# Kernel tuning notes

Measured on AMD Instinct MI355X. Metric: run time of the kernel, lower is better.

The kernel has to match this reference:

```python
"""Hybrid decoder trunk: DEPTH layers of parallel head groups (Hymba-style).

Each layer (sandwich RMSNorm around both sub-layers):
  h = RMSNorm(x); p = h @ W_in (one combined projection, columns partitioned into
  differential-attention q/k/v, GLA q/k/v/output-gate and GLA low-rank gate factor)
  y = concat[DiffAttn(p_da), GLA(p_gla)] @ W_out;  x = x + RMSNorm(y)
  h = RMSNorm(x); y = W_down(silu(a) * u), [a, u] = causal dwconv3(h @ W_up);  x = x + RMSNorm(y)
16 learned meta tokens are prepended before layer 0 and dropped at the end.

Inputs: x (BATCH, SEQ, D_MODEL) float32 plus per-layer stacked parameters.
Output: (BATCH, SEQ, D_MODEL).
"""
import math
import jax, jax.numpy as jnp
from jax import lax
import numpy as np

D_MODEL = 2048
BATCH = 4
SEQ = 2048
DEPTH = 4

N_META = 16
D_MIX = D_MODEL
DA_HEADS = 8
DA_HEAD_DIM = 64
DA_WIDTH = DA_HEADS * 2 * DA_HEAD_DIM
GLA_HEADS = 4
GLA_WIDTH = D_MIX - DA_WIDTH
GLA_HEAD_V = GLA_WIDTH // GLA_HEADS
GLA_KEY_WIDTH = GLA_WIDTH // 2
GLA_HEAD_K = GLA_KEY_WIDTH // GLA_HEADS
GLA_GATE_RANK = 16
GLA_GATE_NORM = 16.0
GLA_CHUNK = 64
Q_BLOCK = 128
D_FF = 5632
CONV_W = 3
EPS = 1e-6
IN_SPLITS = (DA_WIDTH, DA_WIDTH, DA_WIDTH, GLA_KEY_WIDTH, GLA_KEY_WIDTH, GLA_WIDTH, GLA_WIDTH, GLA_GATE_RANK)
IN_COLS = sum(IN_SPLITS)


def rmsnorm(x, g):
    xf = x.astype(jnp.float32)
    y = xf * lax.rsqrt(jnp.mean(xf * xf, axis=-1, keepdims=True) + EPS) * g.astype(jnp.float32)
    return y.astype(x.dtype)


def split_cols(p):
    idx = np.cumsum(IN_SPLITS)[:-1].tolist()
    return jnp.split(p, idx, axis=-1)


def diff_attention(q, k, v, lam, subln_g, lam_init):
    """Causal differential attention, NoPE. q,k,v: (B, L, DA_WIDTH) -> (B, L, DA_WIDTH)."""
    dtype = q.dtype
    B, L, _ = q.shape
    Lp = -(-L // Q_BLOCK) * Q_BLOCK
    nb = Lp // Q_BLOCK
    pad = ((0, 0), (0, Lp - L), (0, 0))
    q = jnp.pad(q.astype(jnp.float32), pad).reshape(B, Lp, DA_HEADS, 2, DA_HEAD_DIM).transpose(0, 2, 3, 1, 4)
    k = jnp.pad(k.astype(jnp.float32), pad).reshape(B, Lp, DA_HEADS, 2, DA_HEAD_DIM).transpose(0, 2, 3, 1, 4)
    v = jnp.pad(v.astype(jnp.float32), pad).reshape(B, Lp, DA_HEADS, 2 * DA_HEAD_DIM).transpose(0, 2, 1, 3)
    q_blocks = q.reshape(B, DA_HEADS, 2, nb, Q_BLOCK, DA_HEAD_DIM).transpose(3, 0, 1, 2, 4, 5)
    kpos = jnp.arange(Lp)
    scale = DA_HEAD_DIM ** -0.5

    def block(args):
        qb, blk = args
        s = jnp.einsum('bhcqd,bhckd->bhcqk', qb, k) * scale
        qpos = blk * Q_BLOCK + jnp.arange(Q_BLOCK)
        mask = kpos[None, :] <= qpos[:, None]
        s = jnp.where(mask, s, -jnp.inf)
        p = jax.nn.softmax(s, axis=-1)
        p_diff = p[:, :, 0] - lam * p[:, :, 1]
        return jnp.einsum('bhqk,bhke->bhqe', p_diff, v)

    o = lax.map(block, (q_blocks, jnp.arange(nb)))
    o = o.transpose(1, 0, 3, 2, 4).reshape(B, Lp, DA_HEADS, 2 * DA_HEAD_DIM)[:, :L]
    o = rmsnorm(o, subln_g) * (1.0 - lam_init)
    return o.reshape(B, L, DA_WIDTH).astype(dtype)


def gla(q, k, v, g_out, gate_lr, w2, b2, norm_g):
    """Chunked gated linear attention. q,k: (B,L,GLA_KEY_WIDTH), v,g_out: (B,L,GLA_WIDTH),
    gate_lr: (B,L,GLA_GATE_RANK). Returns (B, L, GLA_WIDTH)."""
    dtype = v.dtype
    B, L, _ = v.shape
    f32 = jnp.float32
    gk = jax.nn.log_sigmoid(gate_lr.astype(f32) @ w2.astype(f32) + b2.astype(f32)) / GLA_GATE_NORM
    P = GLA_CHUNK - N_META
    T = P + L
    N = T // GLA_CHUNK
    pad = ((0, 0), (P, 0), (0, 0))

    def chunks(t, hd):
        t = jnp.pad(t.astype(f32), pad).reshape(B, N, GLA_CHUNK, GLA_HEADS, hd)
        return t.transpose(0, 3, 1, 2, 4)

    qc = chunks(q, GLA_HEAD_K) * (GLA_HEAD_K ** -0.5)
    kc = chunks(k, GLA_HEAD_K)
    vc = chunks(v, GLA_HEAD_V)
    gc = chunks(gk, GLA_HEAD_K)
    b = jnp.cumsum(gc, axis=3)
    q_in = qc * jnp.exp(b)
    k_in = kc * jnp.exp(-b)
    A = jnp.einsum('bhnid,bhnjd->bhnij', q_in, k_in)
    tril = jnp.tril(jnp.ones((GLA_CHUNK, GLA_CHUNK), dtype=bool))
    A = jnp.where(tril, A, 0.0)
    o_intra = jnp.einsum('bhnij,bhnjv->bhniv', A, vc)
    b_last = b[:, :, :, -1:, :]
    chunk_kv = jnp.einsum('bhncd,bhncv->bhndv', kc * jnp.exp(b_last - b), vc)
    decay = jnp.exp(b_last[:, :, :, 0, :])

    def step(S, inp):
        dec, kv = inp
        return dec[..., None] * S + kv, S

    S0 = jnp.zeros((B, GLA_HEADS, GLA_HEAD_K, GLA_HEAD_V), f32)
    _, S_prev = lax.scan(step, S0, (jnp.moveaxis(decay, 2, 0), jnp.moveaxis(chunk_kv, 2, 0)))
    S_prev = jnp.moveaxis(S_prev, 0, 2)
    o_inter = jnp.einsum('bhncd,bhndv->bhncv', q_in, S_prev)
    o = (o_intra + o_inter).transpose(0, 2, 3, 1, 4).reshape(B, T, GLA_HEADS, GLA_HEAD_V)[:, P:]
    o = rmsnorm(o, norm_g).reshape(B, L, GLA_WIDTH)
    return (o * jax.nn.silu(g_out.astype(f32))).astype(dtype)


def conv_ffn(h, w_up, conv_w, conv_b, w_down):
    """Gated MLP with causal depthwise conv (width 3) between up-projection and activation."""
    L = h.shape[1]
    u = h @ w_up
    up = jnp.pad(u, ((0, 0), (CONV_W - 1, 0), (0, 0)))
    uc = conv_b + sum(conv_w[i] * up[:, i:i + L] for i in range(CONV_W))
    a, val = jnp.split(uc, 2, axis=-1)
    return (jax.nn.silu(a) * val) @ w_down


def setup_inputs(seed: int = 0) -> dict:
    key = jax.random.key(seed)
    ks = jax.random.split(key, 20)
    f32 = jnp.float32

    def nrm(k, shape, scale):
        return jax.random.normal(k, shape, f32) * scale

    def gain(k, shape):
        return 1.0 + 0.05 * jax.random.normal(k, shape, f32)

    return {
        "x": nrm(ks[0], (BATCH, SEQ, D_MODEL), 1.0),
        "meta_tokens": nrm(ks[1], (N_META, D_MODEL), 1.0),
        "pre_mix_g": gain(ks[2], (DEPTH, D_MODEL)),
        "w_in": nrm(ks[3], (DEPTH, D_MODEL, IN_COLS), D_MODEL ** -0.5),
        "da_lambda": nrm(ks[4], (DEPTH, 4, DA_HEAD_DIM), 0.1),
        "da_subln_g": gain(ks[5], (DEPTH, 2 * DA_HEAD_DIM)),
        "gla_gate_w2": nrm(ks[6], (DEPTH, GLA_GATE_RANK, GLA_KEY_WIDTH), GLA_GATE_RANK ** -0.5),
        "gla_gate_b": nrm(ks[7], (DEPTH, GLA_KEY_WIDTH), 0.01),
        "gla_norm_g": gain(ks[8], (DEPTH, GLA_HEAD_V)),
        "w_out": nrm(ks[9], (DEPTH, D_MIX, D_MODEL), D_MIX ** -0.5),
        "post_mix_g": gain(ks[10], (DEPTH, D_MODEL)),
        "pre_ffn_g": gain(ks[11], (DEPTH, D_MODEL)),
        "w_up": nrm(ks[12], (DEPTH, D_MODEL, 2 * D_FF), D_MODEL ** -0.5),
        "conv_w": nrm(ks[13], (DEPTH, CONV_W, 2 * D_FF), CONV_W ** -0.5),
        "conv_b": nrm(ks[14], (DEPTH, 2 * D_FF), 0.01),
        "w_down": nrm(ks[15], (DEPTH, D_FF, D_MODEL), D_FF ** -0.5),
        "post_ffn_g": gain(ks[16], (DEPTH, D_MODEL)),
    }


def reference(x, meta_tokens, pre_mix_g, w_in, da_lambda, da_subln_g, gla_gate_w2, gla_gate_b,
              gla_norm_g, w_out, post_mix_g, pre_ffn_g, w_up, conv_w, conv_b, w_down, post_ffn_g):
    B = x.shape[0]
    meta = jnp.broadcast_to(meta_tokens.astype(x.dtype)[None], (B, N_META, D_MODEL))
    h_res = jnp.concatenate([meta, x], axis=1)
    for l in range(DEPTH):
        lam_init = 0.8 - 0.6 * math.exp(-0.3 * l)
        h = rmsnorm(h_res, pre_mix_g[l])
        q_da, k_da, v_da, q_g, k_g, v_g, g_g, lr_g = split_cols(h @ w_in[l])
        lamv = da_lambda[l].astype(jnp.float32)
        lam = jnp.exp(jnp.sum(lamv[0] * lamv[1])) - jnp.exp(jnp.sum(lamv[2] * lamv[3])) + lam_init
        o_da = diff_attention(q_da, k_da, v_da, lam, da_subln_g[l], lam_init)
        o_gla = gla(q_g, k_g, v_g, g_g, lr_g, gla_gate_w2[l], gla_gate_b[l], gla_norm_g[l])
        y = jnp.concatenate([o_da, o_gla], axis=-1) @ w_out[l]
        h_res = h_res + rmsnorm(y, post_mix_g[l])
        h = rmsnorm(h_res, pre_ffn_g[l])
        y = conv_ffn(h, w_up[l], conv_w[l], conv_b[l], w_down[l])
        h_res = h_res + rmsnorm(y, post_ffn_g[l])
    return h_res[:, N_META:]
```

## Files before the change

kernel.hip:

```cpp
#include <hip/hip_runtime.h>
#include <hip/hip_cooperative_groups.h>
#include <cstdio>
#include <cstdint>
namespace cg = cooperative_groups;
#define MULTI_LAUNCH 0

namespace pg8 {
#define PG8_LAS __attribute__((address_space(3)))
typedef unsigned short bf16_t;
typedef short bf16x8 __attribute__((ext_vector_type(8)));
typedef float f32x4 __attribute__((ext_vector_type(4)));
typedef unsigned u32x4 __attribute__((ext_vector_type(4)));
constexpr int BM = 256, BK = 64, HALF = 128, HTB = HALF * BK * 2  , STAGE_BYTES = 8 * HTB, NXCD = 8, WGM = 8;

__host__ __device__ __forceinline__ int lds_byte(int r, int c) { const int st = (r >> 4) * 2 + (c >> 5), rr = r & 15, cc = c & 31, ob = rr * 64 + cc * 2; return st * 1024 + (ob ^ (((ob >> 9) & 1) << 5)); }
__host__ __device__ __forceinline__ void stage_rc(int b, int& R, int& C) { const int st = b / 1024, sb = b % 1024, swz = sb ^ (((sb >> 9) & 1) << 5); R = (st >> 1) * 16 + swz / 64; C = (st & 1) * 32 + (swz % 64) / 2; }
__host__ __device__ __forceinline__ int perm32(int rho) { const int n = rho >> 4, i = rho & 15; return 8 * (i >> 2) + 4 * n + (i & 3); }

struct Unit { int pm, pn, koff; };
struct Gemm { const bf16_t* A; const bf16_t* Bt; int M, N, K, ld; };

struct StaticOrder {
    int nM, nN, nwg, G, c;
    __host__ __device__ void init(int M, int N, int G_, int c_) { nM = M / BM; nN = N / BM; nwg = nM * nN; G = G_; c = c_; }
    __host__ __device__ bool next(int i, Unit& u) const {
        const long L = (long)i * G + c; if (L >= nwg) return false;
        int wgid = (int)L; { const int q = nwg / NXCD, r = nwg % NXCD, xcd = wgid % NXCD, off = wgid / NXCD; wgid = (xcd < r ? xcd * (q + 1) : r * (q + 1) + (xcd - r) * q) + off; }
        const int nig = WGM * nN, gid = wgid / nig, fm = gid * WGM, gsz = (nM - fm) < WGM ? (nM - fm) : WGM;
        u.pm = fm + ((wgid % nig) % gsz); u.pn = (wgid % nig) / gsz; u.koff = 0; return true;
    }
    __device__ __forceinline__ void a_ready(const Unit&) const {}
    __device__ __forceinline__ void done(const Unit&) const {}
};
__device__ __forceinline__ unsigned cvt_pk_bf16(float lo, float hi) { unsigned r; asm volatile("v_cvt_pk_bf16_f32 %0, %1, %2" : "=v"(r) : "v"(lo), "v"(hi)); return r; }

struct EpiF32 {
    static constexpr bool PERM = false, AFTER_DRAIN = false;
    float* O; int ldc;
    __device__ __forceinline__ void operator()(const f32x4 (&acc)[2][2][4][2], const Unit& u, int wr, int wc, int fr, int fq) const {
        const int row0 = u.pm * BM + wr * 64 + fr, col0 = u.pn * BM + wc * 32 + 4 * fq;
#pragma unroll
        for (int ai = 0; ai < 2; ++ai)
#pragma unroll
            for (int m = 0; m < 4; ++m) { float* rowp = O + (size_t)(row0 + ai * HALF + m * 16) * ldc + col0;
#pragma unroll
                for (int bj = 0; bj < 2; ++bj)
#pragma unroll
                    for (int n = 0; n < 2; ++n) *(f32x4*)(rowp + bj * HALF + n * 16) = acc[ai][bj][m][n]; }
    }
};
struct EpiB16 {
    static constexpr bool PERM = true, AFTER_DRAIN = false;
// ... 41 lines not shown
        }
    }
};


struct EpiPart {
    static constexpr bool PERM = false, AFTER_DRAIN = false;
    float* O; int ldc; int kpiece;
    __device__ __forceinline__ void operator()(const f32x4 (&acc)[2][2][4][2], const Unit& u, int wr, int wc, int fr, int fq) const {
        const int row0 = wr * 64 + fr, col0 = u.pn * BM + wc * 32 + 4 * fq;
        float* base = O + (size_t)(u.koff / kpiece) * 256 * ldc;
#pragma unroll
        for (int ai = 0; ai < 2; ++ai)
#pragma unroll
            for (int m = 0; m < 4; ++m) { float* rowp = base + (size_t)(row0 + ai * HALF + m * 16) * ldc + col0;
#pragma unroll
                for (int bj = 0; bj < 2; ++bj)
#pragma unroll
                    for (int n = 0; n < 2; ++n) *(f32x4*)(rowp + bj * HALF + n * 16) = acc[ai][bj][m][n]; }
    }
};
struct FullOrder32 {
    int G, c;
    __device__ bool next(int i, Unit& u) const { const int L = c + i * G; if (L >= 256) return false; const int x = L & 7, off = L >> 3; u.pm = 4 * x + (off >> 3); u.pn = off & 7; u.koff = 0; return true; }
    __device__ __forceinline__ void a_ready(const Unit&) const {}
    __device__ __forceinline__ void done(const Unit&) const {}
};
struct SplitOrder32 {
    int G, c, nsplit, kpiece;
    __device__ bool next(int i, Unit& u) const { const int q = c + i * G; if (q >= 8 * nsplit) return false; u.pm = 32; u.pn = q & 7; u.koff = (q >> 3) * kpiece; return true; }
    __device__ __forceinline__ void a_ready(const Unit&) const {}
    __device__ __forceinline__ void done(const Unit&) const {}
};
template <class Epi, class Sched, bool ALIGN_EPI = false, bool SP2 = false>
__device__ __forceinline__ void gemm_phase(PG8_LAS unsigned char* lds, const Gemm g, const Sched& S, const Epi& E) {
    int tid_ = threadIdx.x; asm volatile("" : "+v"(tid_));
    const int tid = tid_, wid = __builtin_amdgcn_readfirstlane(tid >> 6), lane = tid & 63, wr = wid >> 2, wc = wid & 3, fr = lane & 15, fq = lane >> 4;
    const int K = g.K, nt = K / BK, LD = g.ld ? g.ld : g.K;
    unsigned voffA[2], voffB[2];
#pragma unroll
    for (int i = 0; i < 2; ++i) { int R, C; stage_rc(tid * 16 + i * 8192, R, C); const int Rb = Epi::PERM ? ((R & ~31) + perm32(R & 31)) : R;
        voffA[i] = (unsigned)(R * LD + C) * 2u; voffB[i] = (unsigned)(Rb * LD + C) * 2u; }
    const size_t kstep = (size_t)(BK * 2);
    const size_t hstep = (size_t)HALF * LD * 2;
    const size_t tstep = 2 * hstep;
    const unsigned ldsw = (unsigned)wid * 1024u;
    const int aoff = lds_byte(wr * 64 + fr, fq * 8), boff = lds_byte(wc * 32 + fr, fq * 8);
#define PG8_SA(b, h) (((b) * 2 + (h)) * HTB)
#define PG8_SB(b, h) ((4 + (b) * 2 + (h)) * HTB)
#define PG8_STAGE(bufoff, gbase, voff) do { _Pragma("unroll") for (int _i = 0; _i < 2; ++_i) \
        __builtin_amdgcn_global_load_lds((const unsigned*)((const char*)(gbase) + (voff)[_i]), (PG8_LAS unsigned*)(lds + (bufoff) + ldsw + _i * 8192), 16, 0, 0); } while (0)
#define PG8_LDA(dst, b, h) do { _Pragma("unroll") for (int m = 0; m < 4; ++m) _Pragma("unroll") for (int k = 0; k < 2; ++k) dst[m][k] = *(const PG8_LAS bf16x8*)(lds + PG8_SA(b, h) + aoff + m * 2048 + k * 1024); } while (0)
#define PG8_LDB(dst, b, h) do { _Pragma("unroll") for (int n = 0; n < 2; ++n) _Pragma("unroll") for (int k = 0; k < 2; ++k) dst[n][k] = *(const PG8_LAS bf16x8*)(lds + PG8_SB(b, h) + boff + n * 2048 + k * 1024); } while (0)
#define PG8_MMA(ai, bj, At, Bt) do { __builtin_amdgcn_s_setprio(1); _Pragma("unroll") for (int m = 0; m < 4; ++m) _Pragma("unroll") for (int n = 0; n < 2; ++n) _Pragma("unroll") for (int k = 0; k < 2; ++k) \
        acc[ai][bj][m][n] = __builtin_amdgcn_mfma_f32_16x16x32_bf16(Bt[n][k], At[m][k], acc[ai][bj][m][n], 0, 0, 0); __builtin_amdgcn_s_setprio(0); } while (0)
#define PG8_WAIT_V(n) asm volatile("s_waitcnt vmcnt(" #n ")" ::: "memory")
#define PG8_WAIT_L(n) asm volatile("s_waitcnt lgkmcnt(" #n ")" ::: "memory")
#define PG8_BAR __builtin_amdgcn_s_barrier()
#define PG8_SCHED __builtin_amdgcn_sched_barrier(0)
    Unit cur, nxt; int ui = 0;
    if (!S.next(0, cur)) return;
    f32x4 acc[2][2][4][2];
#pragma unroll
    for (int a = 0; a < 2; ++a)
#pragma unroll
        for (int b = 0; b < 2; ++b)
#pragma unroll
            for (int m = 0; m < 4; ++m)
#pragma unroll
                for (int n = 0; n < 2; ++n) acc[a][b][m][n] = (f32x4){0.f, 0.f, 0.f, 0.f};
    bf16x8 At[4][2], B0[2][2], B1[2][2];
    const char* cA = (const char*)g.A + (size_t)cur.pm * tstep + (size_t)cur.koff * 2; const char* cB = (const char*)g.Bt + (size_t)cur.pn * tstep + (size_t)cur.koff * 2;
    S.a_ready(cur);
    if constexpr (SP2) {
        PG8_STAGE(PG8_SB(0, 0), cB, voffB); PG8_STAGE(PG8_SB(0, 1), cB + hstep, voffB); PG8_STAGE(PG8_SA(0, 0), cA, voffA); PG8_STAGE(PG8_SA(0, 1), cA + hstep, voffA);
        if (wr == 1) PG8_BAR;
        PG8_WAIT_V(2); PG8_BAR;
        PG8_STAGE(PG8_SB(1, 0), cB + kstep, voffB); PG8_STAGE(PG8_SA(1, 0), cA + kstep, voffA); PG8_STAGE(PG8_SB(1, 1), cB + hstep + kstep, voffB);
        PG8_WAIT_V(6); PG8_BAR;
    } else {
        PG8_STAGE(PG8_SB(0, 0), cB, voffB); PG8_STAGE(PG8_SA(0, 0), cA, voffA); PG8_STAGE(PG8_SB(0, 1), cB + hstep, voffB); PG8_STAGE(PG8_SA(0, 1), cA + hstep, voffA);
        if (wr == 1) PG8_BAR;
        PG8_WAIT_V(4); PG8_BAR;
        PG8_STAGE(PG8_SB(1, 0), cB + kstep, voffB); PG8_STAGE(PG8_SA(1, 0), cA + kstep, voffA); PG8_STAGE(PG8_SB(1, 1), cB + hstep + kstep, voffB);
        PG8_WAIT_V(6); PG8_BAR;
    }
    for (;;) {
        const bool has_next = S.next(ui + 1, nxt);
        const char* nA = has_next ? (const char*)g.A + (size_t)nxt.pm * tstep + (size_t)nxt.koff * 2 : cA; const char* nB = has_next ? (const char*)g.Bt + (size_t)nxt.pn * tstep + (size_t)nxt.koff * 2 : cB;
        for (int t = 0; t < nt; t += 2) {
            const bool last = (t == nt - 2);
            const char* a1 = cA + (size_t)(t + 1) * kstep;
            const char* a2 = last ? nA : cA + (size_t)(t + 2) * kstep; const char* b2 = last ? nB : cB + (size_t)(t + 2) * kstep;
            const char* a3 = a2 + kstep; const char* b3 = b2 + kstep;
            if (last && has_next) S.a_ready(nxt);
            if constexpr (SP2) {
            PG8_LDB(B0, 0, 0); PG8_LDB(B1, 0, 1); PG8_SCHED; PG8_LDA(At, 0, 0); PG8_STAGE(PG8_SA(1, 1), a1 + hstep, voffA);
            PG8_WAIT_V(8); PG8_WAIT_L(0); PG8_BAR; PG8_MMA(0, 0, At, B0); PG8_MMA(0, 1, At, B1); PG8_BAR; PG8_SCHED;
            PG8_LDA(At, 0, 1); PG8_STAGE(PG8_SB(0, 0), b2, voffB); PG8_STAGE(PG8_SB(0, 1), b2 + hstep, voffB); PG8_STAGE(PG8_SA(0, 0), a2, voffA);
            PG8_WAIT_V(8); PG8_WAIT_L(0); PG8_BAR; PG8_MMA(1, 0, At, B0); PG8_MMA(1, 1, At, B1); PG8_BAR; PG8_SCHED;
            PG8_LDB(B0, 1, 0); PG8_LDB(B1, 1, 1); PG8_SCHED; PG8_LDA(At, 1, 0); PG8_STAGE(PG8_SA(0, 1), a2 + hstep, voffA);
            PG8_WAIT_V(8); PG8_WAIT_L(0); PG8_BAR; PG8_MMA(0, 0, At, B0); PG8_MMA(0, 1, At, B1); PG8_BAR; PG8_SCHED;
            PG8_LDA(At, 1, 1); PG8_STAGE(PG8_SB(1, 0), b3, voffB); PG8_STAGE(PG8_SB(1, 1), b3 + hstep, voffB); PG8_STAGE(PG8_SA(1, 0), a3, voffA);
            PG8_WAIT_V(8); PG8_WAIT_L(0); PG8_BAR; PG8_MMA(1, 0, At, B0); PG8_MMA(1, 1, At, B1); PG8_BAR; PG8_SCHED;
            } else {
            PG8_LDB(B0, 0, 0); PG8_SCHED; PG8_LDA(At, 0, 0); PG8_STAGE(PG8_SA(1, 1), a1 + hstep, voffA);
            PG8_WAIT_L(8); PG8_BAR; PG8_WAIT_L(0); PG8_MMA(0, 0, At, B0); PG8_BAR; PG8_SCHED;
            PG8_LDB(B1, 0, 1); PG8_STAGE(PG8_SB(0, 0), b2, voffB);
            PG8_BAR; PG8_WAIT_L(0); PG8_MMA(0, 1, At, B1); PG8_BAR;
            PG8_LDA(At, 0, 1); PG8_STAGE(PG8_SA(0, 0), a2, voffA);
            PG8_BAR; PG8_WAIT_L(0); PG8_MMA(1, 0, At, B0); PG8_BAR; PG8_SCHED;
            PG8_STAGE(PG8_SB(0, 1), b2 + hstep, voffB);
// ... 37 lines not shown
#undef PG8_BAR
#undef PG8_SCHED
}
}

#define LAS __attribute__((address_space(3)))
typedef unsigned short bf16_t;
typedef short bf16x8 __attribute__((ext_vector_type(8)));
typedef float f32x4 __attribute__((ext_vector_type(4)));
typedef float f32x16 __attribute__((ext_vector_type(16)));
typedef unsigned u32x4 __attribute__((ext_vector_type(4)));
typedef unsigned u32x2 __attribute__((ext_vector_type(2)));
typedef float f32x2_t __attribute__((ext_vector_type(2)));
typedef __bf16 bf16x2_t __attribute__((ext_vector_type(2)));

constexpr int DM = 2048, NB = 4, SEQ = 2048, DEPTH = 4, NMETA = 16;
constexpr int LT = SEQ + NMETA;
constexpr int LP = 2112;
constexpr int MP = NB * LP;
constexpr int INC = 6160, INP = 6400;
constexpr int DFF = 5632, DFF2 = 11264;
constexpr float EPS = 1e-6f;
constexpr int NTHR = 512, NWAVE = 8;
constexpr int LDS_BYTES = 135168;

constexpr size_t al256(size_t x) { return (x + 255) & ~(size_t)255; }
constexpr size_t SZ_WIN = (size_t)INP * DM * 2, SZ_WOUT = (size_t)DM * DM * 2, SZ_WUP = (size_t)DFF2 * DM * 2, SZ_WDN = (size_t)DM * DFF * 2;
constexpr size_t WS_WIN = 0;
constexpr size_t WS_WOUT = WS_WIN + DEPTH * SZ_WIN;
constexpr size_t WS_WUP = WS_WOUT + DEPTH * SZ_WOUT;
constexpr size_t WS_WDN = WS_WUP + DEPTH * SZ_WUP;
constexpr size_t WS_X = WS_WDN + DEPTH * SZ_WDN;
constexpr size_t WS_H = WS_X + (size_t)MP * DM * 4;
constexpr size_t WS_P = WS_H + (size_t)MP * DM * 2;
constexpr size_t WS_VTA = WS_P + (size_t)MP * INP * 2;
constexpr size_t WS_VTB = WS_VTA + al256((size_t)NB * 1024 * LP * 2 + 4096);
constexpr size_t WS_OC = WS_VTB + al256((size_t)NB * 1024 * LP * 2 + 4096);
constexpr size_t WS_Y = WS_OC + (size_t)MP * DM * 2;
constexpr size_t WS_U = WS_Y + (size_t)MP * DM * 4;
constexpr size_t WS_G = WS_U + (size_t)MP * DFF2 * 2;
constexpr size_t WS_KV = WS_G + (size_t)MP * DFF * 2;
constexpr size_t WS_SP = WS_KV + (size_t)528 * 32768 * 4;
constexpr size_t WS_DEC = WS_SP + (size_t)528 * 65536;
constexpr size_t WS_PART = WS_DEC + (size_t)528 * 128 * 4;
constexpr size_t WS_CTL = WS_PART + (size_t)22 * 256 * DM * 4;
constexpr size_t CTL_BYTES = 16384;
constexpr size_t WS_END = WS_CTL + CTL_BYTES;

struct Params {
    const float *x, *meta, *pre_mix_g, *w_in, *da_lambda, *da_subln_g, *gate_w2, *gate_b, *gla_norm_g, *w_out, *post_mix_g, *pre_ffn_g, *w_up, *conv_w, *conv_b, *w_down, *post_ffn_g;
    float* out; unsigned char* ws; int ph_lo, ph_hi;
};

__device__ __forceinline__ unsigned pack2(float lo, float hi) { f32x2_t v = {lo, hi}; bf16x2_t b = __builtin_convertvector(v, bf16x2_t); return __builtin_bit_cast(unsigned, b); }
__device__ __forceinline__ float bf2f(unsigned short u) { return __uint_as_float(((unsigned)u) << 16); }
__device__ __forceinline__ float bflo(unsigned u) { return __uint_as_float(u << 16); }
__device__ __forceinline__ float bfhi(unsigned u) { return __uint_as_float(u & 0xffff0000u); }
__device__ __forceinline__ float wave_sum(float v) {
#pragma unroll
    for (int o = 1; o < 64; o <<= 1) v += __shfl_xor(v, o);
    return v;
}
#define MFMA32(a, b, c) __builtin_amdgcn_mfma_f32_32x32x16_bf16((a), (b), (c), 0, 0, 0)
__device__ __forceinline__ bf16x8 pack8(const f32x16& x, int s) {
    u32x4 p; p.x = pack2(x[8 * s + 0], x[8 * s + 1]); p.y = pack2(x[8 * s + 2], x[8 * s + 3]); p.z = pack2(x[8 * s + 4], x[8 * s + 5]); p.w = pack2(x[8 * s + 6], x[8 * s + 7]);
    return __builtin_bit_cast(bf16x8, p);
}
__device__ __forceinline__ int swap23(int i) { return (i & ~12) | ((i & 4) << 1) | ((i & 8) >> 1); }
__device__ __forceinline__ int crow(int r, int hi) { return (r & 3) + 8 * (r >> 2) + 4 * hi; }

struct TItem { const float* W; bf16_t* WT; int K, Nsrc, k0, n0; };
__device__ __forceinline__ void titem_load(const TItem& ti, float (&r)[64], int lane) {
    const int n = ti.n0 + lane; const bool ok = n < ti.Nsrc;
    const float* src = ti.W + (size_t)ti.k0 * ti.Nsrc + n;
#pragma unroll
    for (int i = 0; i < 64; ++i) r[i] = ok ? src[(size_t)i * ti.Nsrc] : 0.f;
}
__device__ __forceinline__ void titem_store(const TItem& ti, const float (&r)[64], LAS float* scr, int lane) {
#pragma unroll
    for (int i = 0; i < 64; ++i) scr[i * 65 + lane] = r[i];
    asm volatile("s_waitcnt lgkmcnt(0)" ::: "memory");
    const int c = lane & 7;
#pragma unroll
    for (int j = 0; j < 8; ++j) { const int nn = (lane >> 3) + 8 * j; const LAS float* s = scr + (8 * c) * 65 + nn;
        u32x4 o; o.x = pack2(s[0 * 65], s[1 * 65]); o.y = pack2(s[2 * 65], s[3 * 65]); o.z = pack2(s[4 * 65], s[5 * 65]); o.w = pack2(s[6 * 65], s[7 * 65]);
        *(u32x4*)(ti.WT + (size_t)(ti.n0 + nn) * ti.K + ti.k0 + 8 * c) = o; }
    asm volatile("s_waitcnt lgkmcnt(0)" ::: "memory");
}

template <int MODE>
__device__ __forceinline__ void row_phase(const float* xin, const float* meta, float* outp, float* X, float* Xw, const float* Y, const float* PART, int nsplit, bf16_t* H, const float* g1, const float* g2, int gw, int ngw, int lane) {
    for (int row = gw; row < MP; row += ngw) {
        const int b = row / LP, t = row - b * LP;
        f32x4 xv[8];
        float* xr = X + (size_t)row * DM;
        if (MODE == 0) {
            const float* src = (t < NMETA) ? meta + (size_t)t * DM : xin + ((size_t)b * SEQ + (t - NMETA)) * DM;
#pragma unroll
            for (int j = 0; j < 8; ++j) xv[j] = (t < LT) ? *(const f32x4*)(src + 4 * (lane + 64 * j)) : (f32x4){0.f, 0.f, 0.f, 0.f};
        } else {
            const float* yr = Y + (size_t)row * DM;
            f32x4 yv[8]; float ss = 0.f;
            if (row >= 8192) {
#pragma unroll
                for (int j = 0; j < 8; ++j) yv[j] = (f32x4){0.f, 0.f, 0.f, 0.f};
                for (int kp = 0; kp < nsplit; ++kp) { const float* pr = PART + ((size_t)kp * 256 + (row - 8192)) * DM;
#pragma unroll
                    for (int j = 0; j < 8; ++j) yv[j] += *(const f32x4*)(pr + 4 * (lane + 64 * j)); }
            } else {
// ... 506 lines not shown
    if (threadIdx.x == 0) { volatile LAS unsigned* st = (volatile LAS unsigned*)((LAS unsigned char*)lds + PTAB + 256); st[0] = 0u; st[1] = 0u; }
    __syncthreads();
    if ((p.ph_hi - p.ph_lo) > 1) (void)xcd_barrier_post((unsigned*)(p.ws + WS_CTL), (volatile LAS unsigned*)((LAS unsigned char*)lds + PTAB + 256));
    const int lo = p.ph_lo, hi_ = p.ph_hi; const bool multi = (hi_ - lo) > 1;
    int ph = 0;
#define IN_PH() (ph >= lo && ph < hi_)
#define SEAM() do { ++ph; if (multi) { if (ph == 1) grid.sync(); else { XcdBarrier xb_; xb_.bar = (unsigned*)(LDWS() + WS_CTL); xb_.x = xb_xcc_id(); xb_.st = (volatile LAS unsigned*)((LAS unsigned char*)lds + PTAB + 256); for (int r3 = 0; r3 < RP_BAR; ++r3) xcd_barrier(xb_); } } } while (0)
#define PH_VARS() int tid_ = threadIdx.x; asm volatile("" : "+v"(tid_)); int bx = blockIdx.x; asm volatile("" : "+s"(bx)); const int G = gridDim.x; \
    const int tid = tid_, lane = tid & 63, wave = __builtin_amdgcn_readfirstlane(tid >> 6); const int gw = bx * NWAVE + wave, ngw = G * NWAVE; \
    unsigned char* ws = LDWS(); LAS unsigned char* ldsa = (LAS unsigned char*)lds; (void)lane; (void)gw; (void)ngw; (void)ldsa; (void)ws

#ifndef NO_PRO
    for (int rp = 0; rp < RP_PRO; ++rp) if (IN_PH()) {
        PH_VARS();
        LAS float* scr = (LAS float*)(ldsa + wave * 16640);
        constexpr int NB_IN = INP / 64, NB_D = DM / 64, NB_UP = DFF2 / 64;
        constexpr int I_IN = (DM / 64) * NB_IN, I_OUT = (DM / 64) * NB_D, I_UP = (DM / 64) * NB_UP, I_DN = (DFF / 64) * NB_D, I_L = I_IN + I_OUT + I_UP + I_DN;
        const float* w_in = LDF(T_W_IN); const float* w_out = LDF(T_W_OUT); const float* w_up = LDF(T_W_UP); const float* w_dn = LDF(T_W_DOWN);
#define TDEC(ti, it_) do { const int l_ = (it_) / I_L; int r_ = (it_) - l_ * I_L; int nblk_; \
            if (r_ < I_IN) { ti.W = w_in + (size_t)l_ * DM * INC; ti.WT = (bf16_t*)(ws + WS_WIN) + (size_t)l_ * INP * DM; ti.K = DM; ti.Nsrc = INC; nblk_ = NB_IN; } \
            else if ((r_ -= I_IN) < I_OUT) { ti.W = w_out + (size_t)l_ * DM * DM; ti.WT = (bf16_t*)(ws + WS_WOUT) + (size_t)l_ * DM * DM; ti.K = DM; ti.Nsrc = DM; nblk_ = NB_D; } \
            else if ((r_ -= I_OUT) < I_UP) { ti.W = w_up + (size_t)l_ * DM * DFF2; ti.WT = (bf16_t*)(ws + WS_WUP) + (size_t)l_ * DFF2 * DM; ti.K = DM; ti.Nsrc = DFF2; nblk_ = NB_UP; } \
            else { r_ -= I_UP; ti.W = w_dn + (size_t)l_ * DFF * DM; ti.WT = (bf16_t*)(ws + WS_WDN) + (size_t)l_ * DM * DFF; ti.K = DFF; ti.Nsrc = DM; nblk_ = NB_D; } \
            const int kb_ = r_ / nblk_; ti.k0 = 64 * kb_; ti.n0 = 64 * (r_ - kb_ * nblk_); } while (0)
        {
            constexpr int NIT = DEPTH * I_L;
            float ra[64], rb[64]; TItem ta, tb;
            int it = gw;
            if (it < NIT) {
                TDEC(ta, it); titem_load(ta, ra, lane);
                for (;;) {
                    const int itb = it + ngw; const bool vb = itb < NIT;
                    if (vb) { TDEC(tb, itb); titem_load(tb, rb, lane); }
                    titem_store(ta, ra, scr, lane);
                    if (!vb) break;
                    it = itb + ngw; const bool va = it < NIT;
                    if (va) { TDEC(ta, it); titem_load(ta, ra, lane); }
                    titem_store(tb, rb, scr, lane);
                    if (!va) break;
                }
            }
        }
#undef TDEC
        row_phase<0>(LDF(T_X), LDF(T_META), nullptr, (float*)(ws + WS_X), (float*)(ws + WS_X), nullptr, nullptr, 0, (bf16_t*)(ws + WS_H), nullptr, LDF(T_PRE_MIX_G), gw, ngw, lane);
    }
#endif
    SEAM();
// ... 5 lines not shown
            pg8::EpiIn E{(bf16_t*)(ws + WS_P), INP, (bf16_t*)(ws + WS_VTA), (bf16_t*)(ws + WS_VTB), LP, 0.125f * 1.4426950408889634f};
#ifndef NO_G1
            pg8::gemm_phase<pg8::EpiIn, pg8::StaticOrder, true, true>(ldsa, g, S, E);
#endif
        }
        SEAM();
        for (int sub = 0; sub < 3; ++sub) {
            for (int rp = 0; rp < RP_MIX; ++rp) if (IN_PH()) {
                PH_VARS();
                const bf16_t* P = (const bf16_t*)(ws + WS_P); bf16_t* OC = (bf16_t*)(ws + WS_OC);
                if (sub == 1) {
                    for (int r2 = 0; r2 < RP_SCAN; ++r2) if (tid < 256 && bx * 256 + tid < 65536) gla_scan((const float*)(ws + WS_KV), (const float*)(ws + WS_DEC), (u32x4*)(ws + WS_SP), bx * 256 + tid);
                } else {
                    if (sub == 0) { for (int r2 = 0; r2 < RP_M1; ++r2) for (int u = G - 1 - bx; u < NGU; u += G) gla_m1(lds, P, (const bf16_t*)(ws + WS_VTB), (float*)(ws + WS_KV), (float*)(ws + WS_DEC), LDF(T_GATE_W2) + (size_t)l * 16 * 512, LDF(T_GATE_B) + (size_t)l * 512, u); }
                    else { for (int r2 = 0; r2 < RP_M3; ++r2) for (int u = bx; u < NGU; u += G) gla_m3(lds, P, (const bf16_t*)(ws + WS_VTB), (const u32x4*)(ws + WS_SP), OC, LDF(T_GATE_W2) + (size_t)l * 16 * 512, LDF(T_GATE_B) + (size_t)l * 512, LDF(T_GLA_NORM_G) + (size_t)l * 256, u); }
                    __syncthreads();
                    float* subg = (float*)(lds + 80000); float* lamw = subg + 128;
                    const float lam_init = 0.8f - 0.6f * __expf(-0.3f * (float)l);
                    if (tid < 128) subg[tid] = LDF(T_DA_SUBLN_G)[(size_t)l * 128 + tid];
                    if (wave == 0) { const float* lv = LDF(T_DA_LAMBDA) + (size_t)l * 256; const float a = wave_sum(lv[lane] * lv[64 + lane]), c2 = wave_sum(lv[128 + lane] * lv[192 + lane]);
                        if (lane == 0) lamw[0] = __expf(a) - __expf(c2) + lam_init; }
                    __syncthreads();
                    const float lam = lamw[0];
                    for (int ra = 0; ra < RP_ATT; ++ra) for (int k = (sub == 0 ? 0 : 1); k * G < 544 && (sub != 0 || k < 1); ++k) {
                        const int j = k * G + ((k & 1) ? (G - 1 - bx) : bx);
                        if (j < 544) attn_unit(lds, P, (const bf16_t*)(ws + WS_VTA), OC, subg, (j & 31) >> 3, j & 7, 16 - (j >> 5), lam, 1.f - lam_init);
                    }
                }
            }
            SEAM();
        }
        for (int rp = 0; rp < RP_G2; ++rp) if (IN_PH()) {
            PH_VARS();
            { pg8::Gemm g{(bf16_t*)(ws + WS_OC), (bf16_t*)(ws + WS_WOUT) + (size_t)l * DM * DM, MP, DM, DM, DM}; pg8::FullOrder32 S{G, bx};
              pg8::EpiF32 E{(float*)(ws + WS_Y), DM};
              pg8::gemm_phase<pg8::EpiF32, pg8::FullOrder32, true, true>(ldsa, g, S, E); }
            __builtin_amdgcn_sched_barrier(0); asm volatile("" : "+s"(bx) :: "memory"); __builtin_amdgcn_sched_barrier(0);
            { int kp = 256; asm volatile("" : "+s"(kp)); pg8::Gemm g{(bf16_t*)(ws + WS_OC), (bf16_t*)(ws + WS_WOUT) + (size_t)l * DM * DM, MP, DM, kp, DM}; pg8::SplitOrder32 S{G, bx, 8, kp};
              pg8::EpiPart E{(float*)(ws + WS_PART), DM, kp};
              pg8::gemm_phase<pg8::EpiPart, pg8::SplitOrder32, true, true>(ldsa, g, S, E); }
        }
        SEAM();
#ifndef NO_ROW
#ifdef RP_ROW
        if (IN_PH()) { PH_VARS(); row_phase<1>(nullptr, nullptr, nullptr, (float*)(ws + WS_X), (float*)(ws + WS_KV), (const float*)(ws + WS_Y), (const float*)(ws + WS_PART), 8, (bf16_t*)(ws + WS_SP), LDF(T_POST_MIX_G) + (size_t)l * DM, LDF(T_PRE_FFN_G) + (size_t)l * DM, gw, ngw, lane); }
#endif
        if (IN_PH()) { PH_VARS(); row_phase<1>(nullptr, nullptr, nullptr, (float*)(ws + WS_X), (float*)(ws + WS_X), (const float*)(ws + WS_Y), (const float*)(ws + WS_PART), 8, (bf16_t*)(ws + WS_H), LDF(T_POST_MIX_G) + (size_t)l * DM, LDF(T_PRE_FFN_G) + (size_t)l * DM, gw, ngw, lane); }
#endif
        SEAM();
        for (int rp = 0; rp < RP_G3; ++rp) if (IN_PH()) {
            PH_VARS();
            pg8::Gemm g{(bf16_t*)(ws + WS_H), (bf16_t*)(ws + WS_WUP) + (size_t)l * DFF2 * DM, MP, DFF2, DM}; pg8::StaticOrder S; S.init(MP, DFF2, G, bx);
            pg8::EpiB16 E{(bf16_t*)(ws + WS_U), DFF2};
#ifndef NO_G3
            pg8::gemm_phase<pg8::EpiB16, pg8::StaticOrder, true, true>(ldsa, g, S, E);
#endif
        }
        SEAM();
#ifndef NO_CONV
        for (int rp = 0; rp < RP_CONV; ++rp) if (IN_PH()) { PH_VARS(); conv_phase((const bf16_t*)(ws + WS_U), (bf16_t*)(ws + WS_G), LDF(T_CONV_W) + (size_t)l * 3 * DFF2, LDF(T_CONV_B) + (size_t)l * DFF2, bx * NTHR + tid, G * NTHR); }
#endif
        SEAM();
        for (int rp = 0; rp < RP_G4; ++rp) if (IN_PH()) {
            PH_VARS();
            { pg8::Gemm g{(bf16_t*)(ws + WS_G), (bf16_t*)(ws + WS_WDN) + (size_t)l * DM * DFF, MP, DM, DFF, DFF}; pg8::FullOrder32 S{G, bx};
              pg8::EpiF32 E{(float*)(ws + WS_Y), DM};
              pg8::gemm_phase<pg8::EpiF32, pg8::FullOrder32, true, true>(ldsa, g, S, E); }
            __builtin_amdgcn_sched_barrier(0); asm volatile("" : "+s"(bx) :: "memory"); __builtin_amdgcn_sched_barrier(0);
            { int kp = 256; asm volatile("" : "+s"(kp)); pg8::Gemm g{(bf16_t*)(ws + WS_G), (bf16_t*)(ws + WS_WDN) + (size_t)l * DM * DFF, MP, DM, kp, DFF}; pg8::SplitOrder32 S{G, bx, 22, kp};
              pg8::EpiPart E{(float*)(ws + WS_PART), DM, kp};
              pg8::gemm_phase<pg8::EpiPart, pg8::SplitOrder32, true, true>(ldsa, g, S, E); }
        }
        SEAM();
#ifndef NO_ROW
        if (IN_PH()) {
            PH_VARS();
            if (l + 1 < DEPTH) row_phase<1>(nullptr, nullptr, nullptr, (float*)(ws + WS_X), (float*)(ws + WS_X), (const float*)(ws + WS_Y), (const float*)(ws + WS_PART), 22, (bf16_t*)(ws + WS_H), LDF(T_POST_FFN_G) + (size_t)l * DM, LDF(T_PRE_MIX_G) + (size_t)(l + 1) * DM, gw, ngw, lane);
            else row_phase<2>(nullptr, nullptr, (float*)ldp_(lds, T_OUT), (float*)(ws + WS_X), (float*)(ws + WS_X), (const float*)(ws + WS_Y), (const float*)(ws + WS_PART), 22, nullptr, LDF(T_POST_FFN_G) + (size_t)l * DM, nullptr, gw, ngw, lane);
        }
#endif
        if (l + 1 < DEPTH) SEAM(); else ++ph;
    }
#undef IN_PH
#undef SEAM
}
constexpr int N_PHASES = 1 + 10 * DEPTH;

#ifndef MULTI_LAUNCH
#define MULTI_LAUNCH 0
#endif
extern "C" void kernel_launch(void* const* d_in, const int* in_sizes, int n_in, void* d_out, int out_size, void* d_ws, size_t ws_size, hipStream_t stream) {
    static int grid = 0;
    if (grid == 0) {
        if (n_in != 17 || ws_size < WS_END) { fprintf(stderr, "kernel_launch: need 17 inputs and %zu bytes of workspace (got %d, %zu)\n", (size_t)WS_END, n_in, ws_size); grid = -1; return; }
        int dev = 0, cus = 0, per_cu = 0;
        hipGetDevice(&dev); hipDeviceGetAttribute(&cus, hipDeviceAttributeMultiprocessorCount, dev);
        if (hipFuncSetAttribute((const void*)hymba_fwd, hipFuncAttributeMaxDynamicSharedMemorySize, LDS_BYTES) != hipSuccess) { fprintf(stderr, "kernel_launch: hipFuncSetAttribute failed\n"); grid = -1; return; }
        if (hipOccupancyMaxActiveBlocksPerMultiprocessor(&per_cu, (const void*)hymba_fwd, NTHR, LDS_BYTES) != hipSuccess || per_cu < 1) { fprintf(stderr, "kernel_launch: occupancy query gave %d\n", per_cu); per_cu = 1; }
        (void)hipGetLastError();
        grid = cus * (per_cu > 1 ? 1 : per_cu);
        if (grid * 256 < 65536) { fprintf(stderr, "kernel_launch: grid %d too small for the GLA scan mapping\n", grid); grid = -1; return; }
    }
    if (grid < 0) return;
    Params p{};
    const float** pp = (const float**)&p;
    for (int i = 0; i < 17; ++i) pp[i] = (const float*)d_in[i];
    p.out = (float*)d_out; p.ws = (unsigned char*)d_ws;
#if MULTI_LAUNCH
    for (int ph = 0; ph < N_PHASES; ++ph) { p.ph_lo = ph; p.ph_hi = ph + 1; hipLaunchKernelGGL(hymba_fwd, dim3(grid), dim3(NTHR), LDS_BYTES, stream, p); }
// ... 9 lines not shown
```

Measured before the change: 5.400 ms.

## Fuse causal dwconv and SiLU gating into the up-projection GEMM epilogue

The up-projection GEMM now computes overlapping 256-row tiles (stride 254, offset -2), so each tile holds its own 2-row causal halo. A new epilogue applies the depthwise conv3, bias and SiLU(a)*u directly on the accumulators, using DPP lane shifts and an LDS halo buffer, and writes only the gated bf16 output. W_up columns are interleaved during transposition so that the a and u columns for a channel land in the same tile. This removes the separate conv phase, one grid-wide seam, and the full write and re-read of the 2*D_FF-wide intermediate, at the cost of about 1% redundant GEMM rows, extra LDS and more epilogue work. The attention unit assignment is also adjusted.

```diff
diff --git a/kernel.hip b/kernel.hip
--- a/kernel.hip
+++ b/kernel.hip
@@ -17,17 +17,17 @@
 __host__ __device__ __forceinline__ void stage_rc(int b, int& R, int& C) { const int st = b / 1024, sb = b % 1024, swz = sb ^ (((sb >> 9) & 1) << 5); R = (st >> 1) * 16 + swz / 64; C = (st & 1) * 32 + (swz % 64) / 2; }
 __host__ __device__ __forceinline__ int perm32(int rho) { const int n = rho >> 4, i = rho & 15; return 8 * (i >> 2) + 4 * n + (i & 3); }
 
-struct Unit { int pm, pn, koff; };
+struct Unit { int pm, pn, koff, arow; };
 struct Gemm { const bf16_t* A; const bf16_t* Bt; int M, N, K, ld; };
 
 struct StaticOrder {
-    int nM, nN, nwg, G, c;
-    __host__ __device__ void init(int M, int N, int G_, int c_) { nM = M / BM; nN = N / BM; nwg = nM * nN; G = G_; c = c_; }
+    int nM, nN, nwg, G, c, rstride, roff;
+    __host__ __device__ void init(int M, int N, int G_, int c_, int rstride_ = BM, int roff_ = 0) { nM = M / BM; nN = N / BM; nwg = nM * nN; G = G_; c = c_; rstride = rstride_; roff = roff_; }
     __host__ __device__ bool next(int i, Unit& u) const {
         const long L = (long)i * G + c; if (L >= nwg) return false;
         int wgid = (int)L; { const int q = nwg / NXCD, r = nwg % NXCD, xcd = wgid % NXCD, off = wgid / NXCD; wgid = (xcd < r ? xcd * (q + 1) : r * (q + 1) + (xcd - r) * q) + off; }
         const int nig = WGM * nN, gid = wgid / nig, fm = gid * WGM, gsz = (nM - fm) < WGM ? (nM - fm) : WGM;
-        u.pm = fm + ((wgid % nig) % gsz); u.pn = (wgid % nig) / gsz; u.koff = 0; return true;
+        u.pm = fm + ((wgid % nig) % gsz); u.pn = (wgid % nig) / gsz; u.koff = 0; u.arow = u.pm * rstride + roff; return true;
     }
     __device__ __forceinline__ void a_ready(const Unit&) const {}
     __device__ __forceinline__ void done(const Unit&) const {}
@@ -115,15 +115,79 @@
 };
 struct FullOrder32 {
     int G, c;
-    __device__ bool next(int i, Unit& u) const { const int L = c + i * G; if (L >= 256) return false; const int x = L & 7, off = L >> 3; u.pm = 4 * x + (off >> 3); u.pn = off & 7; u.koff = 0; return true; }
+    __device__ bool next(int i, Unit& u) const { const int L = c + i * G; if (L >= 256) return false; const int x = L & 7, off = L >> 3; u.pm = 4 * x + (off >> 3); u.pn = off & 7; u.koff = 0; u.arow = u.pm * BM; return true; }
     __device__ __forceinline__ void a_ready(const Unit&) const {}
     __device__ __forceinline__ void done(const Unit&) const {}
 };
 struct SplitOrder32 {
     int G, c, nsplit, kpiece;
-    __device__ bool next(int i, Unit& u) const { const int q = c + i * G; if (q >= 8 * nsplit) return false; u.pm = 32; u.pn = q & 7; u.koff = (q >> 3) * kpiece; return true; }
+    __device__ bool next(int i, Unit& u) const { const int q = c + i * G; if (q >= 8 * nsplit) return false; u.pm = 32; u.pn = q & 7; u.koff = (q >> 3) * kpiece; u.arow = 32 * BM; return true; }
     __device__ __forceinline__ void a_ready(const Unit&) const {}
     __device__ __forceinline__ void done(const Unit&) const {}
+};
+
+__device__ __forceinline__ float dpp_shr1(float old, float v) { return __builtin_bit_cast(float, __builtin_amdgcn_update_dpp(__builtin_bit_cast(int, old), __builtin_bit_cast(int, v), 0x111, 0xf, 0xf, false)); }
+__device__ __forceinline__ float dpp_shr2(float old, float v) { return __builtin_bit_cast(float, __builtin_amdgcn_update_dpp(__builtin_bit_cast(int, old), __builtin_bit_cast(int, v), 0x112, 0xf, 0xf, false)); }
+__device__ __forceinline__ float dpp_ror1(float v) { return __builtin_bit_cast(float, __builtin_amdgcn_update_dpp(0, __builtin_bit_cast(int, v), 0x121, 0xf, 0xf, false)); }
+__device__ __forceinline__ float dpp_ror2(float v) { return __builtin_bit_cast(float, __builtin_amdgcn_update_dpp(0, __builtin_bit_cast(int, v), 0x122, 0xf, 0xf, false)); }
+struct EpiConvGate {
+    static constexpr bool PERM = true, AFTER_DRAIN = false;
+    bf16_t* Gout; const float* cw; const float* cb; PG8_LAS float* halo; int Mrows, LPtok, ldg, dff;
+    __device__ __forceinline__ void operator()(const f32x4 (&acc)[2][2][4][2], const Unit& u, int wr, int wc, int fr, int fq) const {
+        const int g0 = u.arow;
+        const int jc = u.pn * 128 + wc * 32 + 8 * fq;
+        if (fr >= 14) {
+#pragma unroll
+            for (int ai = 0; ai < 2; ++ai) { PG8_LAS float* hp = halo + ((((ai * 2 + wr) * 4 + wc) * 2 + (fr - 14)) * 4 + fq) * 16;
+#pragma unroll
+                for (int bj = 0; bj < 2; ++bj) { *(PG8_LAS f32x4*)(hp + bj * 8) = acc[ai][bj][3][0]; *(PG8_LAS f32x4*)(hp + bj * 8 + 4) = acc[ai][bj][3][1]; } }
+        }
+        asm volatile("s_waitcnt lgkmcnt(0)" ::: "memory"); __builtin_amdgcn_s_barrier(); asm volatile("" ::: "memory");
+        float wa[3][8], wv[3][8], ba[8], bv[8];
+#pragma unroll
+        for (int i = 0; i < 3; ++i)
+#pragma unroll
+            for (int e = 0; e < 8; e += 4) { const f32x4 a = *(const f32x4*)(cw + (size_t)i * 2 * dff + jc + e), v = *(const f32x4*)(cw + (size_t)i * 2 * dff + dff + jc + e);
+                wa[i][e] = a[0]; wa[i][e + 1] = a[1]; wa[i][e + 2] = a[2]; wa[i][e + 3] = a[3]; wv[i][e] = v[0]; wv[i][e + 1] = v[1]; wv[i][e + 2] = v[2]; wv[i][e + 3] = v[3]; }
+#pragma unroll
+        for (int e = 0; e < 8; e += 4) { const f32x4 a = *(const f32x4*)(cb + jc + e), v = *(const f32x4*)(cb + dff + jc + e);
+            ba[e] = a[0]; ba[e + 1] = a[1]; ba[e + 2] = a[2]; ba[e + 3] = a[3]; bv[e] = v[0]; bv[e + 1] = v[1]; bv[e + 2] = v[2]; bv[e + 3] = v[3]; }
+#pragma unroll
+        for (int ai = 0; ai < 2; ++ai) {
+            float h2a[8], h1a[8], h2v[8], h1v[8];
+            { const int pg = ai * 2 + wr - 1;
+              const PG8_LAS float* hp = halo + ((((pg < 0 ? 0 : pg) * 4 + wc) * 2) * 4 + fq) * 16;
+#pragma unroll
+              for (int e = 0; e < 8; e += 4) { const f32x4 x2 = *(const PG8_LAS f32x4*)(hp + e), y2 = *(const PG8_LAS f32x4*)(hp + 8 + e), x1 = *(const PG8_LAS f32x4*)(hp + 64 + e), y1 = *(const PG8_LAS f32x4*)(hp + 64 + 8 + e);
+#pragma unroll
+                  for (int q = 0; q < 4; ++q) { h2a[e + q] = x2[q]; h2v[e + q] = y2[q]; h1a[e + q] = x1[q]; h1v[e + q] = y1[q]; } } }
+#pragma unroll
+            for (int m = 0; m < 4; ++m) {
+                const int i = ai * HALF + wr * 64 + m * 16 + fr, grow = g0 + i;
+                const int b = grow / LPtok, t = grow - b * LPtok;
+                unsigned ow[4];
+#pragma unroll
+                for (int e = 0; e < 8; e += 2) {
+                    float gg[2];
+#pragma unroll
+                    for (int q = 0; q < 2; ++q) {
+                        const int c = e + q; const float a0 = acc[ai][0][m][c >> 2][c & 3], v0 = acc[ai][1][m][c >> 2][c & 3];
+                        float a1, a2, v1, v2;
+                        if (m == 0) { a1 = dpp_shr1(h1a[c], a0); a2 = dpp_shr2(fr == 0 ? h2a[c] : h1a[c], a0); v1 = dpp_shr1(h1v[c], v0); v2 = dpp_shr2(fr == 0 ? h2v[c] : h1v[c], v0); }
+                        else { const float ap = acc[ai][0][m - 1][c >> 2][c & 3], vp = acc[ai][1][m - 1][c >> 2][c & 3];
+                               a1 = dpp_shr1(dpp_ror1(ap), a0); a2 = dpp_shr2(dpp_ror2(ap), a0); v1 = dpp_shr1(dpp_ror1(vp), v0); v2 = dpp_shr2(dpp_ror2(vp), v0); }
+                        if (t < 1) { a1 = 0.f; v1 = 0.f; }
+                        if (t < 2) { a2 = 0.f; v2 = 0.f; }
+                        const float av = ba[c] + wa[0][c] * a2 + wa[1][c] * a1 + wa[2][c] * a0;
+                        const float vv = bv[c] + wv[0][c] * v2 + wv[1][c] * v1 + wv[2][c] * v0;
+                        gg[q] = av / (1.f + __expf(-av)) * vv;
+                    }
+                    ow[e >> 1] = cvt_pk_bf16(gg[0], gg[1]);
+                }
+                if (i >= 2 && grow < Mrows) *(u32x4*)(Gout + (size_t)grow * ldg + jc) = (u32x4){ow[0], ow[1], ow[2], ow[3]};
+            }
+        }
+    }
 };
 template <class Epi, class Sched, bool ALIGN_EPI = false, bool SP2 = false>
 __device__ __forceinline__ void gemm_phase(PG8_LAS unsigned char* lds, const Gemm g, const Sched& S, const Epi& E) {
@@ -163,7 +227,7 @@
 #pragma unroll
                 for (int n = 0; n < 2; ++n) acc[a][b][m][n] = (f32x4){0.f, 0.f, 0.f, 0.f};
     bf16x8 At[4][2], B0[2][2], B1[2][2];
-    const char* cA = (const char*)g.A + (size_t)cur.pm * tstep + (size_t)cur.koff * 2; const char* cB = (const char*)g.Bt + (size_t)cur.pn * tstep + (size_t)cur.koff * 2;
+    const char* cA = (const char*)g.A + (long)cur.arow * (long)(LD * 2) + (size_t)cur.koff * 2; const char* cB = (const char*)g.Bt + (size_t)cur.pn * tstep + (size_t)cur.koff * 2;
     S.a_ready(cur);
     if constexpr (SP2) {
         PG8_STAGE(PG8_SB(0, 0), cB, voffB); PG8_STAGE(PG8_SB(0, 1), cB + hstep, voffB); PG8_STAGE(PG8_SA(0, 0), cA, voffA); PG8_STAGE(PG8_SA(0, 1), cA + hstep, voffA);
@@ -180,7 +244,7 @@
     }
     for (;;) {
         const bool has_next = S.next(ui + 1, nxt);
-        const char* nA = has_next ? (const char*)g.A + (size_t)nxt.pm * tstep + (size_t)nxt.koff * 2 : cA; const char* nB = has_next ? (const char*)g.Bt + (size_t)nxt.pn * tstep + (size_t)nxt.koff * 2 : cB;
+        const char* nA = has_next ? (const char*)g.A + (long)nxt.arow * (long)(LD * 2) + (size_t)nxt.koff * 2 : cA; const char* nB = has_next ? (const char*)g.Bt + (size_t)nxt.pn * tstep + (size_t)nxt.koff * 2 : cB;
         for (int t = 0; t < nt; t += 2) {
             const bool last = (t == nt - 2);
             const char* a1 = cA + (size_t)(t + 1) * kstep;
@@ -264,7 +328,8 @@
 constexpr int DFF = 5632, DFF2 = 11264;
 constexpr float EPS = 1e-6f;
 constexpr int NTHR = 512, NWAVE = 8;
-constexpr int LDS_BYTES = 135168;
+constexpr int LDS_BYTES = 143360;
+constexpr int HALO_OFF = 135168;
 
 constexpr size_t al256(size_t x) { return (x + 255) & ~(size_t)255; }
 constexpr size_t SZ_WIN = (size_t)INP * DM * 2, SZ_WOUT = (size_t)DM * DM * 2, SZ_WUP = (size_t)DFF2 * DM * 2, SZ_WDN = (size_t)DM * DFF * 2;
@@ -311,7 +376,7 @@
 __device__ __forceinline__ int swap23(int i) { return (i & ~12) | ((i & 4) << 1) | ((i & 8) >> 1); }
 __device__ __forceinline__ int crow(int r, int hi) { return (r & 3) + 8 * (r >> 2) + 4 * hi; }
 
-struct TItem { const float* W; bf16_t* WT; int K, Nsrc, k0, n0; };
+struct TItem { const float* W; bf16_t* WT; int K, Nsrc, k0, n0, dn0; };
 __device__ __forceinline__ void titem_load(const TItem& ti, float (&r)[64], int lane) {
     const int n = ti.n0 + lane; const bool ok = n < ti.Nsrc;
     const float* src = ti.W + (size_t)ti.k0 * ti.Nsrc + n;
@@ -326,7 +391,7 @@
 #pragma unroll
     for (int j = 0; j < 8; ++j) { const int nn = (lane >> 3) + 8 * j; const LAS float* s = scr + (8 * c) * 65 + nn;
         u32x4 o; o.x = pack2(s[0 * 65], s[1 * 65]); o.y = pack2(s[2 * 65], s[3 * 65]); o.z = pack2(s[4 * 65], s[5 * 65]); o.w = pack2(s[6 * 65], s[7 * 65]);
-        *(u32x4*)(ti.WT + (size_t)(ti.n0 + nn) * ti.K + ti.k0 + 8 * c) = o; }
+        *(u32x4*)(ti.WT + (size_t)(ti.dn0 + nn) * ti.K + ti.k0 + 8 * c) = o; }
     asm volatile("s_waitcnt lgkmcnt(0)" ::: "memory");
 }
 
@@ -879,7 +944,8 @@
             else if ((r_ -= I_IN) < I_OUT) { ti.W = w_out + (size_t)l_ * DM * DM; ti.WT = (bf16_t*)(ws + WS_WOUT) + (size_t)l_ * DM * DM; ti.K = DM; ti.Nsrc = DM; nblk_ = NB_D; } \
             else if ((r_ -= I_OUT) < I_UP) { ti.W = w_up + (size_t)l_ * DM * DFF2; ti.WT = (bf16_t*)(ws + WS_WUP) + (size_t)l_ * DFF2 * DM; ti.K = DM; ti.Nsrc = DFF2; nblk_ = NB_UP; } \
             else { r_ -= I_UP; ti.W = w_dn + (size_t)l_ * DFF * DM; ti.WT = (bf16_t*)(ws + WS_WDN) + (size_t)l_ * DM * DFF; ti.K = DFF; ti.Nsrc = DM; nblk_ = NB_D; } \
-            const int kb_ = r_ / nblk_; ti.k0 = 64 * kb_; ti.n0 = 64 * (r_ - kb_ * nblk_); } while (0)
+            const int kb_ = r_ / nblk_; ti.k0 = 64 * kb_; ti.n0 = 64 * (r_ - kb_ * nblk_); ti.dn0 = ti.n0; \
+            if (ti.Nsrc == DFF2) { const int j_ = ti.n0 < DFF ? ti.n0 : ti.n0 - DFF; ti.dn0 = 256 * (j_ >> 7) + (j_ & 127) + (ti.n0 < DFF ? 0 : 128); } } while (0)
         {
             constexpr int NIT = DEPTH * I_L;
             float ra[64], rb[64]; TItem ta, tb;
@@ -931,9 +997,9 @@
                         if (lane == 0) lamw[0] = __expf(a) - __expf(c2) + lam_init; }
                     __syncthreads();
                     const float lam = lamw[0];
-                    for (int ra = 0; ra < RP_ATT; ++ra) for (int k = (sub == 0 ? 0 : 1); k * G < 544 && (sub != 0 || k < 1); ++k) {
-                        const int j = k * G + ((k & 1) ? (G - 1 - bx) : bx);
-                        if (j < 544) attn_unit(lds, P, (const bf16_t*)(ws + WS_VTA), OC, subg, (j & 31) >> 3, j & 7, 16 - (j >> 5), lam, 1.f - lam_init);
+                    for (int ra = 0; ra < RP_ATT; ++ra) for (int k = (sub == 0 ? 0 : 2); k * G < 544 && (sub != 0 || k < 2); ++k) {
+                        const int j = (k < 2) ? k * G + ((k & 1) ? (G - 1 - bx) : bx) : k * G + (bx - 16);
+                        if (j < 544 && j >= k * G) attn_unit(lds, P, (const bf16_t*)(ws + WS_VTA), OC, subg, (j & 31) >> 3, j & 7, 16 - (j >> 5), lam, 1.f - lam_init);
                     }
                 }
             }
@@ -959,16 +1025,10 @@
         SEAM();
         for (int rp = 0; rp < RP_G3; ++rp) if (IN_PH()) {
             PH_VARS();
-            pg8::Gemm g{(bf16_t*)(ws + WS_H), (bf16_t*)(ws + WS_WUP) + (size_t)l * DFF2 * DM, MP, DFF2, DM}; pg8::StaticOrder S; S.init(MP, DFF2, G, bx);
-            pg8::EpiB16 E{(bf16_t*)(ws + WS_U), DFF2};
-#ifndef NO_G3
-            pg8::gemm_phase<pg8::EpiB16, pg8::StaticOrder, true, true>(ldsa, g, S, E);
-#endif
-        }
-        SEAM();
-#ifndef NO_CONV
-        for (int rp = 0; rp < RP_CONV; ++rp) if (IN_PH()) { PH_VARS(); conv_phase((const bf16_t*)(ws + WS_U), (bf16_t*)(ws + WS_G), LDF(T_CONV_W) + (size_t)l * 3 * DFF2, LDF(T_CONV_B) + (size_t)l * DFF2, bx * NTHR + tid, G * NTHR); }
-#endif
+            pg8::Gemm g{(bf16_t*)(ws + WS_H), (bf16_t*)(ws + WS_WUP) + (size_t)l * DFF2 * DM, 34 * 256, DFF2, DM}; pg8::StaticOrder S; S.init(34 * 256, DFF2, G, bx, 254, -2);
+            pg8::EpiConvGate E{(bf16_t*)(ws + WS_G), LDF(T_CONV_W) + (size_t)l * 3 * DFF2, LDF(T_CONV_B) + (size_t)l * DFF2, (LAS float*)(ldsa + HALO_OFF), MP, LP, DFF, DFF};
+            pg8::gemm_phase<pg8::EpiConvGate, pg8::StaticOrder, true, true>(ldsa, g, S, E);
+        }
         SEAM();
         for (int rp = 0; rp < RP_G4; ++rp) if (IN_PH()) {
             PH_VARS();
@@ -993,7 +1053,7 @@
 #undef IN_PH
 #undef SEAM
 }
-constexpr int N_PHASES = 1 + 10 * DEPTH;
+constexpr int N_PHASES = 1 + 9 * DEPTH;
 
 #ifndef MULTI_LAUNCH
 #define MULTI_LAUNCH 0
```

After: 5.202 ms. 1.04x faster.
